# Kernel tuning notes

Hardware: AMD Instinct MI355X
Metric: run time of the kernel (lower is better)

Reference implementation:

```python
import math
import jax, jax.numpy as jnp
from jax import lax

D_MODEL = 1024
BATCH = 8
SEQ = 2048
DEPTH = 4
DEC_BATCH = 16
DEC_SEQ = 32
PAST_LEN = 4096

CHUNK = 64
Q_BLOCK = 128
N_A_LAYERS = DEPTH // 2
N_B_LAYERS = DEPTH - N_A_LAYERS
MIX_IN = 3 * D_MODEL // 4
MEM_HEADS = 4
MEM_HEAD_DIM = 64
MEM_WIDTH = MEM_HEADS * MEM_HEAD_DIM
N_MEM = 256
SSM_GROUP = 16
SSM_GROUPS = MIX_IN // SSM_GROUP
SSM_STATE = 64
MLA_HEADS = 12
NOPE_DIM = 64
ROPE_DIM = 32
V_DIM = 64
KV_LORA = 256
Q_LORA = MIX_IN
ROPE_BASE = 10000.0
MLA_SCALE = (NOPE_DIM + ROPE_DIM) ** -0.5
MEM_SCALE = MEM_HEAD_DIM ** -0.5
D_FF = 2816
CONV_W = 3
EPS = 1e-6
NEG_INF = -1e30


def rms_norm(x, g):
    xf = x.astype(jnp.float32)
    y = xf * lax.rsqrt(jnp.mean(xf * xf, axis=-1, keepdims=True) + EPS)
    return (y * g.astype(jnp.float32)).astype(x.dtype)


def rope_angles(pos):
    inv_freq = 1.0 / (ROPE_BASE ** (jnp.arange(0, ROPE_DIM, 2, dtype=jnp.float32) / ROPE_DIM))
    ang = pos.astype(jnp.float32)[:, None] * inv_freq[None, :]
    return jnp.cos(ang), jnp.sin(ang)


def apply_rope(x, cos, sin):
    shape = (cos.shape[0],) + (1,) * (x.ndim - 3) + (cos.shape[1],)
    c, s = cos.reshape(shape), sin.reshape(shape)
    xf = x.astype(jnp.float32)
    half = ROPE_DIM // 2
    x1, x2 = xf[..., :half], xf[..., half:]
    return jnp.concatenate([x1 * c - x2 * s, x2 * c + x1 * s], axis=-1).astype(x.dtype)


def conv_ffn(x, ctx, w_in, conv_w, conv_b, w_out):
    u = x @ w_in
    L = u.shape[1]
    padded = jnp.concatenate([ctx.astype(u.dtype), u], axis=1)
    y = sum((padded[:, k:k + L] * conv_w[k] for k in range(CONV_W)), conv_b)
    a, g = jnp.split(y, 2, axis=-1)
    return (jax.nn.silu(g) * a) @ w_out, padded[:, L:]


def _complex_affine_combine(e1, e2):
    a1r, a1i, b1r, b1i = e1
    a2r, a2i, b2r, b2i = e2
    return (a2r * a1r - a2i * a1i, a2r * a1i + a2i * a1r,
            a2r * b1r - a2i * b1i + b2r, a2r * b1i + a2i * b1r + b2i)


def s5_mixer(u, h0_re, h0_im, a_re, a_im, log_dt, b_re, b_im, c_re, c_im, d_skip, w_glu, b_glu):
    f32 = jnp.float32
    Bsz, L, _ = u.shape
    a_re, a_im = a_re.astype(f32), a_im.astype(f32)
    dt = jnp.exp(log_dt.astype(f32))[:, None]
    mag = jnp.exp(a_re * dt)
    lam_re, lam_im = mag * jnp.cos(a_im * dt), mag * jnp.sin(a_im * dt)
    den = a_re * a_re + a_im * a_im
    x_re = lam_re - 1.0
    f_re = (x_re * a_re + lam_im * a_im) / den
    f_im = (lam_im * a_re - x_re * a_im) / den
    b_re, b_im = b_re.astype(f32), b_im.astype(f32)
    bb_re = f_re[..., None] * b_re - f_im[..., None] * b_im
    bb_im = f_re[..., None] * b_im + f_im[..., None] * b_re
    ug = u.astype(f32).reshape(Bsz, L, SSM_GROUPS, SSM_GROUP)
    bu_re = jnp.einsum('blgc,gnc->blgn', ug, bb_re)
    bu_im = jnp.einsum('blgc,gnc->blgn', ug, bb_im)
    if h0_re is not None:
        h0_re, h0_im = h0_re.astype(f32), h0_im.astype(f32)
        bu_re = bu_re.at[:, 0].add(lam_re * h0_re - lam_im * h0_im)
        bu_im = bu_im.at[:, 0].add(lam_re * h0_im + lam_im * h0_re)
    lam_re_t = jnp.broadcast_to(lam_re, (1, L) + lam_re.shape)
    lam_im_t = jnp.broadcast_to(lam_im, (1, L) + lam_im.shape)
    _, _, h_re, h_im = lax.associative_scan(
        _complex_affine_combine, (lam_re_t, lam_im_t, bu_re, bu_im), axis=1)
    y = (jnp.einsum('blgn,gcn->blgc', h_re, c_re.astype(f32))
         - jnp.einsum('blgn,gcn->blgc', h_im, c_im.astype(f32)))
    y = y.reshape(Bsz, L, MIX_IN) + d_skip.astype(f32) * u.astype(f32)
    y = jax.nn.gelu(y).astype(u.dtype)
    out = y * jax.nn.sigmoid(y @ w_glu + b_glu)
    return out, h_re[:, -1], h_im[:, -1]


def memory_kv(mem, mem_norm_g, w_mem_kv, mem_k_norm_g):
    Bsz, M, _ = mem.shape
    m = rms_norm(mem[None], mem_norm_g[:, None, None, :])
    kv = jnp.einsum('lbmd,ldk->lbmk', m, w_mem_kv)
    k, v = jnp.split(kv, 2, axis=-1)
    k = rms_norm(k.reshape(DEPTH, Bsz, M, MEM_HEADS, MEM_HEAD_DIM), mem_k_norm_g[:, None, None, None, :])
    return k, v.reshape(DEPTH, Bsz, M, MEM_HEADS, MEM_HEAD_DIM)


def memory_attend(q, k, v):
    s = jnp.einsum('bqhd,bkhd->bhqk', q, k, preferred_element_type=jnp.float32) * MEM_SCALE
    p = jax.nn.softmax(s, axis=-1).astype(v.dtype)
    return jnp.einsum('bhqk,bkhd->bqhd', p, v)


def mla_attend(q_nope, q_rope, k_nope, k_rope, v, q_chunk, k_chunk):
    s = (jnp.einsum('bqhd,bkhd->bhqk', q_nope, k_nope, preferred_element_type=jnp.float32)
         + jnp.einsum('bqhd,bkd->bhqk', q_rope, k_rope, preferred_element_type=jnp.float32)) * MLA_SCALE
    s = jnp.where(k_chunk[None, :] <= q_chunk[:, None], s, NEG_INF)
    p = jax.nn.softmax(s, axis=-1).astype(v.dtype)
    return jnp.einsum('bhqk,bkhd->bqhd', p, v)


def mla_attention(q_nope, q_rope, k_nope, k_rope, v, q_pos, k_pos):
    q_chunk, k_chunk = q_pos // CHUNK, k_pos // CHUNK
    Bsz, L = q_nope.shape[:2]
    if L % Q_BLOCK != 0:
        return mla_attend(q_nope, q_rope, k_nope, k_rope, v, q_chunk, k_chunk)
    nb = L // Q_BLOCK

    def to_blocks(t):
        return jnp.moveaxis(t.reshape((Bsz, nb, Q_BLOCK) + t.shape[2:]), 1, 0)

    def one_block(args):
        qn, qr, qc = args
        return mla_attend(qn, qr, k_nope, k_rope, v, qc, k_chunk)

    o = lax.map(one_block, (to_blocks(q_nope), to_blocks(q_rope), q_chunk.reshape(nb, Q_BLOCK)))
    return jnp.moveaxis(o, 0, 1).reshape(Bsz, L, MLA_HEADS, V_DIM)


def trunk(x, mem_k, mem_v, ssm_h0_re, ssm_h0_im, conv_ctx, past_latent, past_krope,
          norm_mix_g, w_mix_in, w_mix_out, norm_ffn_g, w_ffn_in, ffn_conv_w, ffn_conv_b, w_ffn_out,
          mem_q_norm_g,
          ssm_a_re, ssm_a_im, ssm_log_dt, ssm_b_re, ssm_b_im, ssm_c_re, ssm_c_im, ssm_d, w_glu, b_glu,
          kv_norm_g, w_dkv, latent_norm_g, krope_norm_g, w_uk, w_uv, k_nope_norm_g,
          q_latent_norm_g, w_uq, q_nope_norm_g, q_rope_norm_g):
    Bsz, L, _ = x.shape
    past = 0 if past_latent is None else past_latent.shape[1]
    q_pos = past + jnp.arange(L, dtype=jnp.int32)
    cos, sin = rope_angles(q_pos)
    if conv_ctx is None:
        conv_ctx = jnp.zeros((DEPTH, Bsz, CONV_W - 1, 2 * D_FF), x.dtype)
    h = x
    ssm_re_out, ssm_im_out, conv_out = [], [], []
    for layer in range(DEPTH):
        z = rms_norm(h, norm_mix_g[layer]) @ w_mix_in[layer]
        z_mix, z_mem = z[..., :MIX_IN], z[..., MIX_IN:]
        mq = rms_norm(z_mem.reshape(Bsz, L, MEM_HEADS, MEM_HEAD_DIM), mem_q_norm_g[layer])
        mem_out = memory_attend(mq, mem_k[layer], mem_v[layer]).reshape(Bsz, L, MEM_WIDTH)
        if layer < N_A_LAYERS:
            i = layer
            mix_out, hr, hi = s5_mixer(
                z_mix,
                None if ssm_h0_re is None else ssm_h0_re[i],
                None if ssm_h0_im is None else ssm_h0_im[i],
                ssm_a_re[i], ssm_a_im[i], ssm_log_dt[i], ssm_b_re[i], ssm_b_im[i],
                ssm_c_re[i], ssm_c_im[i], ssm_d[i], w_glu[i], b_glu[i])
            ssm_re_out.append(hr)
            ssm_im_out.append(hi)
        else:
            if layer == N_A_LAYERS:
                ckv = rms_norm(h, kv_norm_g) @ w_dkv
                new_latent = rms_norm(ckv[..., :KV_LORA], latent_norm_g)
                new_krope = apply_rope(rms_norm(ckv[..., KV_LORA:], krope_norm_g), cos, sin)
                if past_latent is None:
                    latent_all, krope_all = new_latent, new_krope
                else:
                    latent_all = jnp.concatenate([past_latent.astype(new_latent.dtype), new_latent], axis=1)
                    krope_all = jnp.concatenate([past_krope.astype(new_krope.dtype), new_krope], axis=1)
                Lk = latent_all.shape[1]
                k_pos = jnp.arange(Lk, dtype=jnp.int32)
                k_nope = rms_norm((latent_all @ w_uk).reshape(Bsz, Lk, MLA_HEADS, NOPE_DIM), k_nope_norm_g)
                v_all = (latent_all @ w_uv).reshape(Bsz, Lk, MLA_HEADS, V_DIM)
            j = layer - N_A_LAYERS
            q = (rms_norm(z_mix, q_latent_norm_g[j]) @ w_uq[j]).reshape(Bsz, L, MLA_HEADS, NOPE_DIM + ROPE_DIM)
            q_nope = rms_norm(q[..., :NOPE_DIM], q_nope_norm_g[j])
            q_rope = apply_rope(rms_norm(q[..., NOPE_DIM:], q_rope_norm_g[j]), cos, sin)
            mix_out = mla_attention(q_nope, q_rope, k_nope, krope_all, v_all, q_pos, k_pos).reshape(Bsz, L, MIX_IN)
        h = h + jnp.concatenate([mix_out, mem_out], axis=-1) @ w_mix_out[layer]
        f, ctx = conv_ffn(rms_norm(h, norm_ffn_g[layer]), conv_ctx[layer], w_ffn_in[layer],
                          ffn_conv_w[layer], ffn_conv_b[layer], w_ffn_out[layer])
        conv_out.append(ctx)
        h = h + f
    return h, new_latent, new_krope, jnp.stack(ssm_re_out), jnp.stack(ssm_im_out), jnp.stack(conv_out)


def setup_inputs(seed: int = 0) -> dict:
    key = jax.random.key(seed)
    ks = iter(jax.random.split(key, 64))
    f32 = jnp.float32

    def nrm(shape, scale=1.0):
        return scale * jax.random.normal(next(ks), shape, f32)

    def gain(shape):
        return 1.0 + nrm(shape, 0.05)

    D = D_MODEL
    inp = {}
    inp["x_prompt"] = nrm((BATCH, SEQ, D))
    inp["x_sample"] = nrm((DEC_BATCH, DEC_SEQ, D))
    inp["cache_mla_latent"] = nrm((DEC_BATCH, PAST_LEN, KV_LORA))
    inp["cache_mla_krope"] = nrm((DEC_BATCH, PAST_LEN, ROPE_DIM))
    inp["cache_mem_k"] = nrm((DEPTH, DEC_BATCH, N_MEM, MEM_HEADS, MEM_HEAD_DIM))
# ... rest of the reference not shown
```

## Files before the change

### kernel.hip

```cpp
#include <hip/hip_runtime.h>
#include <hip/hip_cooperative_groups.h>
#include <cstdio>
#include <cstdint>
namespace cg = cooperative_groups;

#define DI __device__ __forceinline__
#define LAS __attribute__((address_space(3)))
typedef unsigned short bf16_t;
typedef short bf16x8 __attribute__((ext_vector_type(8)));
typedef float f32x4 __attribute__((ext_vector_type(4)));
typedef float f32x2 __attribute__((ext_vector_type(2)));
typedef float f32x16 __attribute__((ext_vector_type(16)));
typedef unsigned u32x4 __attribute__((ext_vector_type(4)));
typedef unsigned u32x2 __attribute__((ext_vector_type(2)));
typedef __bf16 bfv2 __attribute__((ext_vector_type(2)));

constexpr int DM = 1024, SEQ = 2048, NB = 8, MP = NB * SEQ, DB = 16, DS = 32, MS = DB * DS, MT = MP + MS;
constexpr int PAST = 4096, LKS = PAST + DS;
constexpr int NLAT = MP + DB * LKS;
constexpr int SHALF = 8 * LKS;
constexpr int FF = 2816, FH = 1408;
constexpr int NMEM = 256;
constexpr float EPS = 1e-6f;
constexpr float LOG2E = 1.4426950408889634f;
// ... 269 lines not shown
#undef PG8_SA
#undef PG8_SB
#undef PG8_STAGE
#undef PG8_LDA
#undef PG8_LDB
#undef PG8_MMA
#undef PG8_WAIT_V
#undef PG8_WAIT_L
#undef PG8_BAR
#undef PG8_SCHED
}
}

struct Frame {
    LAS unsigned char* lds;
    int tid, lane, wave, gw, ngw;
};
typedef const __attribute__((address_space(4))) Params* PP;
DI PP getp() { PP q = (PP)__builtin_amdgcn_kernarg_segment_ptr(); asm volatile("" : "+s"(q)); return q; }
#define IN(i) (getp()->in[i])
#define OUTP (getp()->out)
#define WSB(off) ((bf16_t*)(getp()->ws + (off)))
#define WSF(off) ((float*)(getp()->ws + (off)))

DI int map_row(int mode, int n0) {
    if (mode == 1) { const int tile = n0 >> 8, w = (n0 & 255) >> 6, bj = (n0 & 63) >> 5; return tile * 256 + 128 * bj + 32 * w; }
    if (mode == 2) { if (n0 < FF) { const int hf = n0 / FH; return hf * FF + (n0 - hf * FH); } const int c = n0 - FF; const int hf = c / FH; return hf * FF + FH + (c - hf * FH); }
    return n0;
}
DI void conv_weight(const Frame& F, const float* W, int ldw, int K, int N, const float* gain, bf16_t* WT, int mode) {
    LAS float* scr = (LAS float*)(F.lds + F.wave * 16384);
    const int nblk = N / 32, nitems = (K / 64) * nblk, lane = F.lane;
    for (int it = F.gw; it < nitems; it += F.ngw) {
        const int kb = it / nblk, nb = it - kb * nblk, k0 = kb * 64, n0 = nb * 32, drow0 = map_row(mode, n0);
#pragma unroll 8
        for (int i = 0; i < 32; ++i) { const int kk = 2 * i + (lane >> 5); const float gsc = gain ? gain[k0 + kk] : 1.f;
            scr[kk * 33 + (lane & 31)] = W[(size_t)(k0 + kk) * ldw + n0 + (lane & 31)] * gsc; }
        LDS_WAIT();
        const int c = lane & 7;
#pragma unroll
        for (int j = 0; j < 4; ++j) { const int n = (lane >> 3) + 8 * j; const LAS float* s = scr + (8 * c) * 33 + n;
            u32x4 o; o.x = pk2(s[0 * 33], s[1 * 33]); o.y = pk2(s[2 * 33], s[3 * 33]); o.z = pk2(s[4 * 33], s[5 * 33]); o.w = pk2(s[6 * 33], s[7 * 33]);
            *(u32x4*)(WT + (size_t)(drow0 + n) * K + k0 + 8 * c) = o; }
        LDS_WAIT();
    }
}
DI void conv_small_weights(const Frame& F, int l) {
    const int s = l & 1;
    conv_weight(F, IN(11) + (size_t)l * DM * DM, DM, DM, DM, IN(10) + l * DM, WSB(WS_WMIXIN + s * 2 * MiB), 0);
    conv_weight(F, IN(12) + (size_t)l * DM * DM, DM, DM, DM, nullptr, WSB(WS_WMIXOUT + s * 2 * MiB), 0);
    if (l < 2) conv_weight(F, IN(30) + (size_t)l * 768 * 768, 768, 768, 768, nullptr, WSB(WS_WGU + s * 2 * MiB), 0);
    else conv_weight(F, IN(40) + (size_t)(l - 2) * 768 * 1152, 1152, 768, 1152, IN(39) + (l - 2) * 768, WSB(WS_WGU + s * 2 * MiB), 0);
}
DI void conv_ffnin(const Frame& F, int l) { conv_weight(F, IN(14) + (size_t)l * DM * 2 * FF, 2 * FF, DM, 2 * FF, IN(13) + l * DM, WSB(WS_WFFNIN), 2); }
DI void conv_ffnout(const Frame& F, int l) { conv_weight(F, IN(17) + (size_t)l * FF * DM, DM, FF, DM, nullptr, WSB(WS_WFFNOUT), 0); }

DI void rows_x(const Frame& F) {
    float* h = OUTP + O_Y; bf16_t* hb = WSB(WS_HB); float* part = WSF(WS_PARTH);
    for (int row = F.gw; row < MT; row += F.ngw) {
        const float* src = row < MP ? IN(0) + (size_t)row * DM : IN(1) + (size_t)(row - MP) * DM;
        float ss = 0.f;
#pragma unroll
        for (int j = 0; j < 4; ++j) { const f32x4 v = *(const f32x4*)(src + j * 256 + F.lane * 4);
            ss += (v.x * v.x + v.y * v.y) + (v.z * v.z + v.w * v.w);
            *(f32x4*)(h + (size_t)row * DM + j * 256 + F.lane * 4) = v;
            u32x2 w; w.x = pk2(v.x, v.y); w.y = pk2(v.z, v.w); *(u32x2*)(hb + (size_t)row * DM + j * 256 + F.lane * 4) = w; }
        ss = wave_sum(ss);
        if (F.lane < 16) part[(size_t)row * 16 + F.lane] = F.lane == 0 ? ss : 0.f;
    }
}
DI void rows_mem(const Frame& F) {
    bf16_t* mb = WSB(WS_MEMB); float* rs = WSF(WS_RSMEM);
    for (int row = F.gw; row < NB * NMEM; row += F.ngw) {
        const float* src = IN(9) + (size_t)row * DM; float ss = 0.f;
#pragma unroll
        for (int j = 0; j < 4; ++j) { const f32x4 v = *(const f32x4*)(src + j * 256 + F.lane * 4);
            ss += (v.x * v.x + v.y * v.y) + (v.z * v.z + v.w * v.w);
            u32x2 w; w.x = pk2(v.x, v.y); w.y = pk2(v.z, v.w); *(u32x2*)(mb + (size_t)row * DM + j * 256 + F.lane * 4) = w; }
        ss = wave_sum(ss);
        if (F.lane == 0) rs[row] = __builtin_amdgcn_rsqf(ss * (1.f / DM) + EPS);
    }
}
DI void rows_cache(const Frame& F) {
    bf16_t* lat = WSB(WS_LAT); bf16_t* kr = WSB(WS_KR);
    for (int row = F.gw; row < DB * PAST; row += F.ngw) {
        const int b = row / PAST, p = row - b * PAST; const size_t drow = (size_t)MP + (size_t)b * LKS + p;
        const f32x4 v = *(const f32x4*)(IN(2) + (size_t)row * 256 + F.lane * 4);
        u32x2 w; w.x = pk2(v.x, v.y); w.y = pk2(v.z, v.w); *(u32x2*)(lat + drow * 256 + F.lane * 4) = w;
    }
    for (int r8 = F.gw; r8 < DB * PAST / 8; r8 += F.ngw) {
        const int row = r8 * 8 + (F.lane >> 3); const int b = row / PAST, p = row - b * PAST; const size_t drow = (size_t)MP + (size_t)b * LKS + p;
        const f32x4 v = *(const f32x4*)(IN(3) + (size_t)row * 32 + (F.lane & 7) * 4);
        u32x2 w; w.x = pk2(v.x, v.y); w.y = pk2(v.z, v.w); *(u32x2*)(kr + drow * 32 + (F.lane & 7) * 4) = w;
    }
}
DI void kv_finalize(const Frame& F) {
    const float* raw = WSF(WS_KVRAW); float* ok = OUTP + O_MEMK; float* ov = OUTP + O_MEMV;
    for (int it = F.gw; it < 4 * NB * NMEM; it += F.ngw) {
        const int l = it / (NB * NMEM), row = it - l * (NB * NMEM); const int c = F.lane * 4;
        const f32x4 k = *(const f32x4*)(raw + (size_t)row * 2048 + l * 512 + c);
        const f32x4 v = *(const f32x4*)(raw + (size_t)row * 2048 + l * 512 + 256 + c);
        float ss = (k.x * k.x + k.y * k.y) + (k.z * k.z + k.w * k.w);
        ss += __shfl_xor(ss, 1); ss += __shfl_xor(ss, 2); ss += __shfl_xor(ss, 4); ss += __shfl_xor(ss, 8);
        const float rn = __builtin_amdgcn_rsqf(ss * (1.f / 64.f) + EPS);
        const f32x4 gv = *(const f32x4*)(IN(21) + l * 64 + (c & 63));
        *(f32x4*)(ok + ((size_t)l * NB * NMEM + row) * 256 + c) = k * rn * gv;
        *(f32x4*)(ov + ((size_t)l * NB * NMEM + row) * 256 + c) = v;
    }
}

template <int PASS>
DI void s5_pass(const Frame& F, int l) {
    const int lane = F.lane, r = lane & 31, hh = lane >> 5, fr = lane & 15, fq = lane >> 4;
    const bf16_t* zb = WSB(WS_ZB); bf16_t* yb = WSB(WS_QB);
    LAS unsigned char* hs = F.lds + F.wave * 8704;
    const int NPI = NB * 48 * 16, NSI = DB * 48;
    const int tokoff = 16 * ((r >> 2) & 1) + (r & 3) + 4 * (r >> 3);
    for (int it = F.gw; it < NPI + NSI; it += F.ngw) {
        int b, g, st, nblk, rowb, nsub; const bool smp = it >= NPI; f32x2* s16;
        if (!smp) { b = it / (48 * 16); const int rem = it - b * 48 * 16; g = rem >> 4; st = rem & 15; nblk = 4; rowb = b * SEQ + st * 128; nsub = 128; s16 = (f32x2*)(getp()->ws + WS_S16P) + (size_t)b * 128 * 48 * 64; }
        else { const int i2 = it - NPI; b = i2 / 48; g = i2 - b * 48; st = 0; nblk = 1; rowb = MP + b * DS; nsub = 2; s16 = (f32x2*)(getp()->ws + WS_S16S) + (size_t)b * 2 * 48 * 64; }
        const int lg = l * 48 + g;
        const float dt = expf(IN(24)[lg]);
        float lre[2], lim[2]; bf16x8 bfrag[4];
#pragma unroll
        for (int ni = 0; ni < 2; ++ni) {
            const int n = r + 32 * ni;
            const float are = IN(22)[lg * 64 + n], aim = IN(23)[lg * 64 + n];
            const float mag = expf(are * dt); float sn, cs; sincos_ang(aim * dt, sn, cs);
            lre[ni] = mag * cs; lim[ni] = mag * sn;
            const float den = 1.f / (are * are + aim * aim), xre = lre[ni] - 1.f;
            const float fre = (xre * are + lim[ni] * aim) * den, fim = (lim[ni] * are - xre * aim) * den;
            const float* pbr = IN(25) + ((size_t)lg * 64 + n) * 16 + 8 * hh; const float* pbi = IN(26) + ((size_t)lg * 64 + n) * 16 + 8 * hh;
            const f32x4 br0 = *(const f32x4*)pbr, br1 = *(const f32x4*)(pbr + 4), bi0 = *(const f32x4*)pbi, bi1 = *(const f32x4*)(pbi + 4);
            float bre[8] = {br0.x, br0.y, br0.z, br0.w, br1.x, br1.y, br1.z, br1.w}, bim[8] = {bi0.x, bi0.y, bi0.z, bi0.w, bi1.x, bi1.y, bi1.z, bi1.w};
            float o1[8], o2[8];
#pragma unroll
            for (int j = 0; j < 8; ++j) { o1[j] = fre * bre[j] - fim * bim[j]; o2[j] = fre * bim[j] + fim * bre[j]; }
            bfrag[ni * 2] = pack8(o1); bfrag[ni * 2 + 1] = pack8(o2);
        }
        float sre[2] = {0.f, 0.f}, sim[2] = {0.f, 0.f};
        float l16re[2], l16im[2]; float hre[2] = {0.f, 0.f}, him[2] = {0.f, 0.f};
        bf16x8 cfrag[4];
        if (PASS == 2) {
#pragma unroll
            for (int ni = 0; ni < 2; ++ni) { float a = lre[ni], bq = lim[ni];
#pragma unroll
                for (int q = 0; q < 4; ++q) { const float t = a * a - bq * bq; bq = 2.f * a * bq; a = t; }
                l16re[ni] = a; l16im[ni] = bq; }
            if (smp) {
#pragma unroll
                for (int ni = 0; ni < 2; ++ni) { const size_t ix = (((size_t)l * DB + b) * 48 + g) * 64 + r + 32 * ni; hre[ni] = IN(6)[ix]; him[ni] = IN(7)[ix]; }
            }
            for (int j = 0; j < st * 8; ++j) {
#pragma unroll
                for (int ni = 0; ni < 2; ++ni) { const f32x2 sv = s16[((size_t)j * 48 + g) * 64 + r + 32 * ni];
                    const float t = l16re[ni] * hre[ni] - l16im[ni] * him[ni] + sv.x; him[ni] = l16re[ni] * him[ni] + l16im[ni] * hre[ni] + sv.y; hre[ni] = t; }
            }
#pragma unroll
            for (int ks = 0; ks < 4; ++ks) {
                const f32x4 cr = *(const f32x4*)(IN(27) + ((size_t)lg * 16 + fr) * 64 + 16 * ks + 4 * fq);
                const f32x4 ci = *(const f32x4*)(IN(28) + ((size_t)lg * 16 + fr) * 64 + 16 * ks + 4 * fq);
                float cc[8] = {cr.x, -ci.x, cr.y, -ci.y, cr.z, -ci.z, cr.w, -ci.w};
                cfrag[ks] = pack8(cc);
            }
        }
        for (int blk = 0; blk < nblk; ++blk) {
            const int row0 = rowb + blk * 32;
            const bf16x8 ua = *(const bf16x8*)(zb + (size_t)(row0 + tokoff) * DM + g * 16 + 8 * hh);
            f32x16 acc[4];
#pragma unroll
            for (int v = 0; v < 4; ++v) { f32x16 z;
#pragma unroll
                for (int i = 0; i < 16; ++i) z[i] = 0.f;
                acc[v] = __builtin_amdgcn_mfma_f32_32x32x16_bf16(ua, bfrag[v], z, 0, 0, 0); }
            if (PASS == 1) {
                sre[0] = sre[1] = sim[0] = sim[1] = 0.f;
#pragma unroll
                for (int i = 0; i < 16; ++i)
#pragma unroll
                    for (int ni = 0; ni < 2; ++ni) { const float t = lre[ni] * sre[ni] - lim[ni] * sim[ni] + acc[2 * ni][i]; sim[ni] = lre[ni] * sim[ni] + lim[ni] * sre[ni] + acc[2 * ni + 1][i]; sre[ni] = t; }
                const int sub = st * 8 + blk * 2 + hh;
#pragma unroll
                for (int ni = 0; ni < 2; ++ni) s16[((size_t)sub * 48 + g) * 64 + r + 32 * ni] = (f32x2){sre[ni], sim[ni]};
            } else {
                const int sub0 = st * 8 + blk * 2;
                f32x2 sv0[2], sv1[2];
#pragma unroll
                for (int ni = 0; ni < 2; ++ni) { sv0[ni] = s16[((size_t)sub0 * 48 + g) * 64 + r + 32 * ni]; sv1[ni] = s16[((size_t)(sub0 + 1) * 48 + g) * 64 + r + 32 * ni]; }
#pragma unroll
                for (int ni = 0; ni < 2; ++ni) {
                    const float m1re = l16re[ni] * hre[ni] - l16im[ni] * him[ni] + sv0[ni].x, m1im = l16re[ni] * him[ni] + l16im[ni] * hre[ni] + sv0[ni].y;
                    sre[ni] = hh ? m1re : hre[ni]; sim[ni] = hh ? m1im : him[ni];
                    hre[ni] = l16re[ni] * m1re - l16im[ni] * m1im + sv1[ni].x; him[ni] = l16re[ni] * m1im + l16im[ni] * m1re + sv1[ni].y;
                }
#pragma unroll
                for (int i = 0; i < 16; ++i)
#pragma unroll
                    for (int ni = 0; ni < 2; ++ni) { const float t = lre[ni] * sre[ni] - lim[ni] * sim[ni] + acc[2 * ni][i]; sim[ni] = lre[ni] * sim[ni] + lim[ni] * sre[ni] + acc[2 * ni + 1][i]; sre[ni] = t;
                        *(LAS unsigned*)(hs + (16 * hh + i) * 272 + (r + 32 * ni) * 4) = pk2(sre[ni], sim[ni]); }
                LDS_WAIT();
#pragma unroll
                for (int tb = 0; tb < 2; ++tb) {
                    f32x4 ya = {0.f, 0.f, 0.f, 0.f};
#pragma unroll
                    for (int ks = 0; ks < 4; ++ks) { const bf16x8 af = *(const LAS bf16x8*)(hs + (16 * tb + fr) * 272 + (32 * ks + 8 * fq) * 2);
                        ya = __builtin_amdgcn_mfma_f32_16x16x32_bf16(af, cfrag[ks], ya, 0, 0, 0); }
                    const float dsk = IN(29)[l * 768 + g * 16 + fr];
#pragma unroll
                    for (int j = 0; j < 4; ++j) {
                        const int row = row0 + 16 * tb + 4 * fq + j;
                        const float u = bf2f(zb[(size_t)row * DM + g * 16 + fr]);
                        const float y = ya[j] + dsk * u;
                        const float z2 = 1.5957691216f * (y + 0.044715f * y * y * y);
                        const float ge = y - y / (1.f + __expf(z2));
                        yb[(size_t)row * 768 + g * 16 + fr] = (bf16_t)(pk2(ge, 0.f) & 0xffffu);
                    }
                }
                LDS_WAIT();
                const bool lastblk = smp ? true : (st == 15 && blk == 3);
                if (lastblk && hh == 1) {
                    float* ore = OUTP + (smp ? O_SRES : O_SREP); float* oim = OUTP + (smp ? O_SIMS : O_SIMP);
                    const int nbt = smp ? DB : NB;
#pragma unroll
                    for (int ni = 0; ni < 2; ++ni) { const size_t ix = (((size_t)l * nbt + b) * 48 + g) * 64 + r + 32 * ni; ore[ix] = sre[ni]; oim[ix] = sim[ni]; }
                }
            }
        }
    }
}

struct AttnSrc {
    const bf16_t* kn; const bf16_t* kr; const bf16_t* vt; int ldv;
    const float* kf; const float* vf;
};
template <bool MLA>
DI void load_q(bf16x8 (&qf)[MLA ? 6 : 4], const bf16_t* qrow, const float* g_nope, const float* g_rope, float pos, float qscale, int hh) {
    float x[4][8]; float ss = 0.f;
#pragma unroll
    for (int s = 0; s < 4; ++s) { unpack8(*(const bf16x8*)(qrow + 16 * s + 8 * hh), x[s]);
#pragma unroll
        for (int j = 0; j < 8; ++j) ss += x[s][j] * x[s][j]; }
    ss += __shfl_xor(ss, 32);
    const float rn = __builtin_amdgcn_rsqf(ss * (1.f / 64.f) + EPS) * qscale;
#pragma unroll
    for (int s = 0; s < 4; ++s) { float o[8];
#pragma unroll
        for (int j = 0; j < 8; ++j) o[j] = x[s][j] * rn * g_nope[16 * s + 8 * hh + j];
        qf[s] = pack8(o); }
    if constexpr (MLA) {
        float x1[8], x2[8]; unpack8(*(const bf16x8*)(qrow + 64 + 8 * hh), x1); unpack8(*(const bf16x8*)(qrow + 80 + 8 * hh), x2);
        float s2 = 0.f;
#pragma unroll
        for (int j = 0; j < 8; ++j) s2 += x1[j] * x1[j] + x2[j] * x2[j];
        s2 += __shfl_xor(s2, 32);
        const float rr = __builtin_amdgcn_rsqf(s2 * (1.f / 32.f) + EPS);
        float o1[8], o2[8];
#pragma unroll
        for (int j = 0; j < 8; ++j) {
            const int i = 8 * hh + j;
            const float a1 = x1[j] * rr * g_rope[i], a2 = x2[j] * rr * g_rope[16 + i];
            const float invf = exp2f(-(float)i * 0.8304820237218406f);
            float sn, cs; sincos_ang(pos * invf, sn, cs);
            o1[j] = (a1 * cs - a2 * sn) * qscale; o2[j] = (a2 * cs + a1 * sn) * qscale;
        }
        qf[4] = pack8(o1); qf[5] = pack8(o2);
    }
}
template <bool MLA>
DI void attn_tiles(const bf16x8 (&qf)[MLA ? 6 : 4], const AttnSrc& S, int t0, int t1, float& m, float& l, f32x16 (&o)[2], int r, int hh) {
    constexpr int NS = MLA ? 6 : 4;
    for (int t = t0; t < t1; ++t) {
        const int key0 = t * 32;
        bf16x8 kfr[NS];
        if constexpr (MLA) {
#pragma unroll
            for (int s = 0; s < 4; ++s) kfr[s] = *(const bf16x8*)(S.kn + (size_t)(key0 + r) * 768 + 16 * s + 8 * hh);
#pragma unroll
            for (int s = 0; s < 2; ++s) kfr[4 + s] = *(const bf16x8*)(S.kr + (size_t)(key0 + r) * 32 + 16 * s + 8 * hh);
        } else {
#pragma unroll
            for (int s = 0; s < 4; ++s) { const float* pk = S.kf + (size_t)(key0 + r) * 256 + 16 * s + 8 * hh; const f32x4 a = *(const f32x4*)pk, b = *(const f32x4*)(pk + 4);
                float xx[8] = {a.x, a.y, a.z, a.w, b.x, b.y, b.z, b.w}; kfr[s] = pack8(xx); }
        }
        bf16x8 vfr[2][2];
        if constexpr (MLA) {
#pragma unroll
            for (int blk = 0; blk < 2; ++blk)
#pragma unroll
                for (int s = 0; s < 2; ++s) { const bf16_t* pv = S.vt + (size_t)(32 * blk + r) * S.ldv + key0 + 16 * s + 4 * hh;
                    const u32x2 lo = *(const u32x2*)pv, hi = *(const u32x2*)(pv + 8); u32x4 w = {lo.x, lo.y, hi.x, hi.y}; vfr[blk][s] = __builtin_bit_cast(bf16x8, w); }
        } else {
#pragma unroll
            for (int blk = 0; blk < 2; ++blk)
#pragma unroll
                for (int s = 0; s < 2; ++s) { float xx[8];
#pragma unroll
                    for (int j = 0; j < 8; ++j) { const int key = key0 + 16 * s + 8 * (j >> 2) + 4 * hh + (j & 3); xx[j] = S.vf[(size_t)key * 256 + 32 * blk + r]; }
                    vfr[blk][s] = pack8(xx); }
        }
        f32x16 st;
#pragma unroll
        for (int i = 0; i < 16; ++i) st[i] = 0.f;
#pragma unroll
        for (int s = 0; s < NS; ++s) st = __builtin_amdgcn_mfma_f32_32x32x16_bf16(kfr[s], qf[s], st, 0, 0, 0);
        float mt = st[0];
#pragma unroll
        for (int i = 1; i < 16; ++i) mt = fmaxf(mt, st[i]);
        mt = fmaxf(mt, __shfl_xor(mt, 32));
        const float mn = fmaxf(m, mt), alpha = exp2f(m - mn);
        m = mn;
        float ps = 0.f; float p[16];
#pragma unroll
        for (int i = 0; i < 16; ++i) { p[i] = exp2f(st[i] - mn); ps += p[i]; }
        l = l * alpha + ps;
#pragma unroll
        for (int blk = 0; blk < 2; ++blk)
#pragma unroll
            for (int i = 0; i < 16; ++i) o[blk][i] *= alpha;
        bf16x8 pf[2]; pf[0] = pack8(p); pf[1] = pack8(p + 8);
#pragma unroll
        for (int blk = 0; blk < 2; ++blk)
#pragma unroll
            for (int s = 0; s < 2; ++s) o[blk] = __builtin_amdgcn_mfma_f32_32x32x16_bf16(vfr[blk][s], pf[s], o[blk], 0, 0, 0);
    }
}
DI void attn_store(const f32x16 (&o)[2], float l, bf16_t* orow  , int hh) {
    const float inv = 1.f / (l + __shfl_xor(l, 32));
#pragma unroll
    for (int blk = 0; blk < 2; ++blk)
#pragma unroll
        for (int i4 = 0; i4 < 4; ++i4) { u32x2 w; w.x = pk2(o[blk][4 * i4] * inv, o[blk][4 * i4 + 1] * inv); w.y = pk2(o[blk][4 * i4 + 2] * inv, o[blk][4 * i4 + 3] * inv);
            *(u32x2*)(orow + 32 * blk + 8 * i4 + 4 * hh) = w; }
}
DI void zero_o(f32x16 (&o)[2]) {
#pragma unroll
    for (int blk = 0; blk < 2; ++blk)
#pragma unroll
        for (int i = 0; i < 16; ++i) o[blk][i] = 0.f;
}

DI void mem_attn(const Frame& F, int l) {
    const int r = F.lane & 31, hh = F.lane >> 5; bf16_t* zb = WSB(WS_ZB);
    const int NPI = NB * 4 * 64, NSI = DB * 4;
    for (int it = F.gw; it < NPI + NSI; it += F.ngw) {
        int h, row0; const float *kp, *vp;
        if (it < NPI) { const int b = it >> 8, rem = it & 255; h = rem >> 6; row0 = b * SEQ + (rem & 63) * 32;
            kp = OUTP + O_MEMK + ((size_t)l * NB + b) * NMEM * 256; vp = OUTP + O_MEMV + ((size_t)l * NB + b) * NMEM * 256; }
        else { const int i2 = it - NPI, b = i2 >> 2; h = i2 & 3; row0 = MP + b * DS;
            kp = IN(4) + ((size_t)l * DB + b) * NMEM * 256; vp = IN(5) + ((size_t)l * DB + b) * NMEM * 256; }
        bf16_t* qrow = zb + (size_t)(row0 + r) * DM + 768 + h * 64;
        bf16x8 qf[4]; load_q<false>(qf, qrow, IN(20) + l * 64, nullptr, 0.f, 0.125f * LOG2E, hh);
        AttnSrc S; S.kn = nullptr; S.kr = nullptr; S.vt = nullptr; S.ldv = 0; S.kf = kp + h * 64; S.vf = vp + h * 64;
        float m = -INFINITY, lsum = 0.f; f32x16 o[2]; zero_o(o);
        attn_tiles<false>(qf, S, 0, NMEM / 32, m, lsum, o, r, hh);
        attn_store(o, lsum, qrow, hh);
    }
}
constexpr float MLA_QS = 0.10206207261596577f * LOG2E;
DI void mla_prompt(const Frame& F, int j) {
    const int r = F.lane & 31, hh = F.lane >> 5; bf16_t* zb = WSB(WS_ZB); const bf16_t* qb = WSB(WS_QB);
    const int NI = NB * 12 * 64;
    for (int k = 0;; ++k) {
        const int it = k * F.ngw + ((k & 1) ? (F.ngw - 1 - F.gw) : F.gw);
        if (k * F.ngw >= NI) break;
        if (it >= NI) continue;
        const int qblk = 63 - it / 96, rem = it % 96, b = rem / 12, h = rem % 12;
        const int row0 = b * SEQ + qblk * 32;
        bf16x8 qf[6]; load_q<true>(qf, qb + (size_t)(row0 + r) * 1280 + h * 96, IN(41) + j * 64, IN(42) + j * 32, (float)(qblk * 32 + r), MLA_QS, hh);
        AttnSrc S; S.kn = WSB(WS_KNP) + (size_t)b * SEQ * 768 + h * 64; S.kr = WSB(WS_KR) + (size_t)b * SEQ * 32;
        S.vt = WSB(WS_VTP) + (size_t)h * 64 * MP + (size_t)b * SEQ; S.ldv = MP; S.kf = nullptr; S.vf = nullptr;
        float m = -INFINITY, lsum = 0.f; f32x16 o[2]; zero_o(o);
        attn_tiles<true>(qf, S, 0, 2 * ((qblk >> 1) + 1), m, lsum, o, r, hh);
        attn_store(o, lsum, zb + (size_t)(row0 + r) * DM + h * 64, hh);
    }
}
DI void mla_sample(const Frame& F, int j, int half) {
    const int r = F.lane & 31, hh = F.lane >> 5; bf16_t* zb = WSB(WS_ZB); const bf16_t* qb = WSB(WS_QB);
    LAS float* Os = (LAS float*)F.lds; LAS float* Ms = (LAS float*)(F.lds + 65536); LAS float* Ls = (LAS float*)(F.lds + 65536 + 1024);
    for (int it = blockIdx.x; it < 96; it += gridDim.x) {
        const int bl = it / 12, h = it % 12, b = half * 8 + bl; const int row0 = MP + b * DS;
        bf16x8 qf[6]; load_q<true>(qf, qb + (size_t)(row0 + r) * 1280 + h * 96, IN(41) + j * 64, IN(42) + j * 32, (float)(PAST + r), MLA_QS, hh);
        AttnSrc S; S.kn = WSB(WS_KNS) + (size_t)bl * LKS * 768 + h * 64; S.kr = WSB(WS_KR) + ((size_t)MP + (size_t)b * LKS) * 32;
        S.vt = WSB(WS_VTS) + (size_t)h * 64 * SHALF + (size_t)bl * LKS; S.ldv = SHALF; S.kf = nullptr; S.vf = nullptr;
        float m = -INFINITY, lsum = 0.f; f32x16 o[2]; zero_o(o);
        const int t0 = F.wave * 17, t1 = (t0 + 17) < 129 ? (t0 + 17) : 129;
        attn_tiles<true>(qf, S, t0, t1, m, lsum, o, r, hh);
        const float lt = lsum + __shfl_xor(lsum, 32);
        if (hh == 0) { Ms[F.wave * 32 + r] = m; Ls[F.wave * 32 + r] = lt; }
#pragma unroll
        for (int blk = 0; blk < 2; ++blk)
#pragma unroll
            for (int i = 0; i < 16; ++i) { const int dv = 32 * blk + (i & 3) + 8 * (i >> 2) + 4 * hh; Os[(F.wave * 64 + dv) * 32 + r] = o[blk][i]; }
        __syncthreads();
        {
            const int q = F.tid & 31, dg = F.tid >> 5;
            float M = Ms[q];
#pragma unroll
            for (int w = 1; w < 8; ++w) M = fmaxf(M, Ms[w * 32 + q]);
            float L = 0.f, acc[4] = {0.f, 0.f, 0.f, 0.f};
#pragma unroll
            for (int w = 0; w < 8; ++w) { const float f = exp2f(Ms[w * 32 + q] - M); L += Ls[w * 32 + q] * f;
#pragma unroll
                for (int d = 0; d < 4; ++d) acc[d] += Os[(w * 64 + dg * 4 + d) * 32 + q] * f; }
            const float inv = 1.f / L;
            u32x2 w2; w2.x = pk2(acc[0] * inv, acc[1] * inv); w2.y = pk2(acc[2] * inv, acc[3] * inv);
            *(u32x2*)(zb + (size_t)(row0 + q) * DM + h * 64 + dg * 4) = w2;
        }
        __syncthreads();
    }
}

DI void latent_rows(const Frame& F) {
    const float* ckv = WSF(WS_CKV); bf16_t* lat = WSB(WS_LAT); bf16_t* kr = WSB(WS_KR);
    for (int row = F.gw; row < MT; row += F.ngw) {
        size_t drow; float* olat; float* okr; float pos;
        if (row < MP) { drow = row; olat = OUTP + O_LATP + (size_t)row * 256; okr = OUTP + O_KRP + (size_t)row * 32; pos = (float)(row & (SEQ - 1)); }
        else { const int rs = row - MP, b = rs >> 5, t = rs & 31; drow = (size_t)MP + (size_t)b * LKS + PAST + t; olat = OUTP + O_LATS + (size_t)rs * 256; okr = OUTP + O_KRS + (size_t)rs * 32; pos = (float)(PAST + t); }
        const f32x4 v = *(const f32x4*)(ckv + (size_t)row * 512 + F.lane * 4);
        const float ss = wave_sum((v.x * v.x + v.y * v.y) + (v.z * v.z + v.w * v.w));
        const float rn = __builtin_amdgcn_rsqf(ss * (1.f / 256.f) + EPS);
        const f32x4 o = v * rn * *(const f32x4*)(IN(34) + F.lane * 4);
        *(f32x4*)(olat + F.lane * 4) = o;
        u32x2 w; w.x = pk2(o.x, o.y); w.y = pk2(o.z, o.w); *(u32x2*)(lat + drow * 256 + F.lane * 4) = w;
        const float kv = F.lane < 32 ? ckv[(size_t)row * 512 + 256 + (F.lane & 31)] : 0.f;
        const float s2 = wave_sum(kv * kv);
        const float xn = kv * __builtin_amdgcn_rsqf(s2 * (1.f / 32.f) + EPS) * IN(35)[F.lane & 31];
        const float other = __shfl_xor(xn, 16);
        const int i = F.lane & 15; const float invf = exp2f(-(float)i * 0.8304820237218406f);
        float sn, cs; sincos_ang(pos * invf, sn, cs);
        const float ro = (F.lane & 16) ? (xn * cs + other * sn) : (xn * cs - other * sn);
        if (F.lane < 32) { okr[F.lane] = ro; kr[drow * 32 + F.lane] = (bf16_t)(pk2(ro, 0.f) & 0xffffu); }
    }
}

DI void conv_ffn(const Frame& F, int l, int half) {
    const bf16_t* ub = WSB(WS_UB); bf16_t* act = WSB(WS_ACT);
    const float* cw = IN(15) + (size_t)l * 3 * 2 * FF; const float* cb = IN(16) + (size_t)l * 2 * FF;
    const int NG = FH / 8;
    const int total = MT * NG;
    for (int idx = blockIdx.x * 512 + F.tid; idx < total; idx += gridDim.x * 512) {
        const int row = idx / NG, c = (idx - row * NG) * 8;
        int t, L, b; const bool smp = row >= MP;
        if (!smp) { b = row >> 11; t = row & (SEQ - 1); L = SEQ; } else { const int rs = row - MP; b = rs >> 5; t = rs & 31; L = DS; }
        const int ca = half * FH + c, cgt = FF + half * FH + c;
        float ya[8], yg[8];
        { const f32x4 b0 = *(const f32x4*)(cb + ca), b1 = *(const f32x4*)(cb + ca + 4), g0 = *(const f32x4*)(cb + cgt), g1 = *(const f32x4*)(cb + cgt + 4);
          ya[0] = b0.x; ya[1] = b0.y; ya[2] = b0.z; ya[3] = b0.w; ya[4] = b1.x; ya[5] = b1.y; ya[6] = b1.z; ya[7] = b1.w;
          yg[0] = g0.x; yg[1] = g0.y; yg[2] = g0.z; yg[3] = g0.w; yg[4] = g1.x; yg[5] = g1.y; yg[6] = g1.z; yg[7] = g1.w; }
        float ua2[8], ug2[8];
#pragma unroll
        for (int k = 0; k < 3; ++k) {
            const int tt = t - 2 + k;
            float xa[8], xg[8];
            if (tt >= 0) { unpack8(*(const bf16x8*)(ub + (size_t)(row - 2 + k) * FF + c), xa); unpack8(*(const bf16x8*)(ub + (size_t)(row - 2 + k) * FF + FH + c), xg); }
            else if (smp) { const float* cx = IN(8) + (((size_t)l * DB + b) * 2 + (tt + 2)) * 2 * FF;
                const f32x4 a0 = *(const f32x4*)(cx + ca), a1 = *(const f32x4*)(cx + ca + 4), g0 = *(const f32x4*)(cx + cgt), g1 = *(const f32x4*)(cx + cgt + 4);
                xa[0] = a0.x; xa[1] = a0.y; xa[2] = a0.z; xa[3] = a0.w; xa[4] = a1.x; xa[5] = a1.y; xa[6] = a1.z; xa[7] = a1.w;
                xg[0] = g0.x; xg[1] = g0.y; xg[2] = g0.z; xg[3] = g0.w; xg[4] = g1.x; xg[5] = g1.y; xg[6] = g1.z; xg[7] = g1.w; }
            else {
#pragma unroll
                for (int q = 0; q < 8; ++q) { xa[q] = 0.f; xg[q] = 0.f; } }
            const f32x4 wa0 = *(const f32x4*)(cw + (size_t)k * 2 * FF + ca), wa1 = *(const f32x4*)(cw + (size_t)k * 2 * FF + ca + 4);
            const f32x4 wg0 = *(const f32x4*)(cw + (size_t)k * 2 * FF + cgt), wg1 = *(const f32x4*)(cw + (size_t)k * 2 * FF + cgt + 4);
            const float wa[8] = {wa0.x, wa0.y, wa0.z, wa0.w, wa1.x, wa1.y, wa1.z, wa1.w}, wg[8] = {wg0.x, wg0.y, wg0.z, wg0.w, wg1.x, wg1.y, wg1.z, wg1.w};
#pragma unroll
            for (int q = 0; q < 8; ++q) { ya[q] += wa[q] * xa[q]; yg[q] += wg[q] * xg[q]; if (k == 2) { ua2[q] = xa[q]; ug2[q] = xg[q]; } }
        }
        float o[8];
#pragma unroll
        for (int q = 0; q < 8; ++q) o[q] = ya[q] * yg[q] / (1.f + __expf(-yg[q]));
        *(bf16x8*)(act + (size_t)row * FH + c) = pack8(o);
        if (t >= L - 2) {
            float* cs = OUTP + (smp ? O_CONVS : O_CONVP) + (((size_t)l * (smp ? DB : NB) + b) * 2 + (t - (L - 2))) * 2 * FF;
            *(f32x4*)(cs + ca) = (f32x4){ua2[0], ua2[1], ua2[2], ua2[3]}; *(f32x4*)(cs + ca + 4) = (f32x4){ua2[4], ua2[5], ua2[6], ua2[7]};
            *(f32x4*)(cs + cgt) = (f32x4){ug2[0], ug2[1], ug2[2], ug2[3]}; *(f32x4*)(cs + cgt + 4) = (f32x4){ug2[4], ug2[5], ug2[6], ug2[7]};
        }
// ... 115 lines not shown
```

Before: 6.371 ms.

## Software-prefetch K/V tiles in attention and batch loads in SSM scan

The attention tile loop now loads the next K/V tile into registers before computing on the current one (double-buffering for MLA; for the memory path the next tile is loaded at the end of the iteration). The SSM scan kernel batches eight state-prefix loads ahead of the serial recurrence, preloads all input fragments for up to four row blocks, and hoists the skip-input and D-coefficient loads ahead of the MFMA/LDS section. The aim is to hide global-memory latency behind compute, at the cost of higher register pressure that may reduce occupancy.

```diff
diff --git a/kernel.hip b/kernel.hip
--- a/kernel.hip
+++ b/kernel.hip
@@ -445,10 +445,16 @@
 #pragma unroll
                 for (int ni = 0; ni < 2; ++ni) { const size_t ix = (((size_t)l * DB + b) * 48 + g) * 64 + r + 32 * ni; hre[ni] = IN(6)[ix]; him[ni] = IN(7)[ix]; }
             }
-            for (int j = 0; j < st * 8; ++j) {
-#pragma unroll
-                for (int ni = 0; ni < 2; ++ni) { const f32x2 sv = s16[((size_t)j * 48 + g) * 64 + r + 32 * ni];
-                    const float t = l16re[ni] * hre[ni] - l16im[ni] * him[ni] + sv.x; him[ni] = l16re[ni] * him[ni] + l16im[ni] * hre[ni] + sv.y; hre[ni] = t; }
+            for (int j0 = 0; j0 < st * 8; j0 += 8) {
+                f32x2 svb[8][2];
+#pragma unroll
+                for (int q = 0; q < 8; ++q)
+#pragma unroll
+                    for (int ni = 0; ni < 2; ++ni) svb[q][ni] = s16[((size_t)(j0 + q) * 48 + g) * 64 + r + 32 * ni];
+#pragma unroll
+                for (int q = 0; q < 8; ++q)
+#pragma unroll
+                    for (int ni = 0; ni < 2; ++ni) { const float t = l16re[ni] * hre[ni] - l16im[ni] * him[ni] + svb[q][ni].x; him[ni] = l16re[ni] * him[ni] + l16im[ni] * hre[ni] + svb[q][ni].y; hre[ni] = t; }
             }
 #pragma unroll
             for (int ks = 0; ks < 4; ++ks) {
@@ -458,9 +464,14 @@
                 cfrag[ks] = pack8(cc);
             }
         }
-        for (int blk = 0; blk < nblk; ++blk) {
+        bf16x8 uall[4];
+#pragma unroll
+        for (int blk = 0; blk < 4; ++blk) uall[blk] = *(const bf16x8*)(zb + (size_t)(rowb + (blk < nblk ? blk : 0) * 32 + tokoff) * DM + g * 16 + 8 * hh);
+#pragma unroll
+        for (int blk = 0; blk < 4; ++blk) {
+            if (blk >= nblk) break;
             const int row0 = rowb + blk * 32;
-            const bf16x8 ua = *(const bf16x8*)(zb + (size_t)(row0 + tokoff) * DM + g * 16 + 8 * hh);
+            const bf16x8 ua = uall[blk];
             f32x16 acc[4];
 #pragma unroll
             for (int v = 0; v < 4; ++v) { f32x16 z;
@@ -478,6 +489,12 @@
                 for (int ni = 0; ni < 2; ++ni) s16[((size_t)sub * 48 + g) * 64 + r + 32 * ni] = (f32x2){sre[ni], sim[ni]};
             } else {
                 const int sub0 = st * 8 + blk * 2;
+                float uval[2][4];
+#pragma unroll
+                for (int tb = 0; tb < 2; ++tb)
+#pragma unroll
+                    for (int j = 0; j < 4; ++j) uval[tb][j] = bf2f(zb[(size_t)(row0 + 16 * tb + 4 * fq + j) * DM + g * 16 + fr]);
+                const float dsk = IN(29)[l * 768 + g * 16 + fr];
                 f32x2 sv0[2], sv1[2];
 #pragma unroll
                 for (int ni = 0; ni < 2; ++ni) { sv0[ni] = s16[((size_t)sub0 * 48 + g) * 64 + r + 32 * ni]; sv1[ni] = s16[((size_t)(sub0 + 1) * 48 + g) * 64 + r + 32 * ni]; }
@@ -499,11 +516,10 @@
 #pragma unroll
                     for (int ks = 0; ks < 4; ++ks) { const bf16x8 af = *(const LAS bf16x8*)(hs + (16 * tb + fr) * 272 + (32 * ks + 8 * fq) * 2);
                         ya = __builtin_amdgcn_mfma_f32_16x16x32_bf16(af, cfrag[ks], ya, 0, 0, 0); }
-                    const float dsk = IN(29)[l * 768 + g * 16 + fr];
 #pragma unroll
                     for (int j = 0; j < 4; ++j) {
                         const int row = row0 + 16 * tb + 4 * fq + j;
-                        const float u = bf2f(zb[(size_t)row * DM + g * 16 + fr]);
+                        const float u = uval[tb][j];
                         const float y = ya[j] + dsk * u;
                         const float z2 = 1.5957691216f * (y + 0.044715f * y * y * y);
                         const float ge = y - y / (1.f + __expf(z2));
@@ -561,37 +577,38 @@
     }
 }
 template <bool MLA>
+DI void attn_loadkv(const AttnSrc& S, int key0, bf16x8 (&kfr)[MLA ? 6 : 4], bf16x8 (&vfr)[2][2], int r, int hh) {
+    if constexpr (MLA) {
+#pragma unroll
+        for (int s = 0; s < 4; ++s) kfr[s] = *(const bf16x8*)(S.kn + (size_t)(key0 + r) * 768 + 16 * s + 8 * hh);
+#pragma unroll
+        for (int s = 0; s < 2; ++s) kfr[4 + s] = *(const bf16x8*)(S.kr + (size_t)(key0 + r) * 32 + 16 * s + 8 * hh);
+#pragma unroll
+        for (int blk = 0; blk < 2; ++blk)
+#pragma unroll
+            for (int s = 0; s < 2; ++s) { const bf16_t* pv = S.vt + (size_t)(32 * blk + r) * S.ldv + key0 + 16 * s + 4 * hh;
+                const u32x2 lo = *(const u32x2*)pv, hi = *(const u32x2*)(pv + 8); u32x4 w = {lo.x, lo.y, hi.x, hi.y}; vfr[blk][s] = __builtin_bit_cast(bf16x8, w); }
+    } else {
+#pragma unroll
+        for (int s = 0; s < 4; ++s) { const float* pk = S.kf + (size_t)(key0 + r) * 256 + 16 * s + 8 * hh; const f32x4 a = *(const f32x4*)pk, b = *(const f32x4*)(pk + 4);
+            float xx[8] = {a.x, a.y, a.z, a.w, b.x, b.y, b.z, b.w}; kfr[s] = pack8(xx); }
+#pragma unroll
+        for (int blk = 0; blk < 2; ++blk)
+#pragma unroll
+            for (int s = 0; s < 2; ++s) { float xx[8];
+#pragma unroll
+                for (int j = 0; j < 8; ++j) { const int key = key0 + 16 * s + 8 * (j >> 2) + 4 * hh + (j & 3); xx[j] = S.vf[(size_t)key * 256 + 32 * blk + r]; }
+                vfr[blk][s] = pack8(xx); }
+    }
+}
+template <bool MLA>
 DI void attn_tiles(const bf16x8 (&qf)[MLA ? 6 : 4], const AttnSrc& S, int t0, int t1, float& m, float& l, f32x16 (&o)[2], int r, int hh) {
     constexpr int NS = MLA ? 6 : 4;
+    bf16x8 kfr[NS], vfr[2][2];
+    attn_loadkv<MLA>(S, t0 * 32, kfr, vfr, r, hh);
     for (int t = t0; t < t1; ++t) {
-        const int key0 = t * 32;
-        bf16x8 kfr[NS];
-        if constexpr (MLA) {
-#pragma unroll
-            for (int s = 0; s < 4; ++s) kfr[s] = *(const bf16x8*)(S.kn + (size_t)(key0 + r) * 768 + 16 * s + 8 * hh);
-#pragma unroll
-            for (int s = 0; s < 2; ++s) kfr[4 + s] = *(const bf16x8*)(S.kr + (size_t)(key0 + r) * 32 + 16 * s + 8 * hh);
-        } else {
-#pragma unroll
-            for (int s = 0; s < 4; ++s) { const float* pk = S.kf + (size_t)(key0 + r) * 256 + 16 * s + 8 * hh; const f32x4 a = *(const f32x4*)pk, b = *(const f32x4*)(pk + 4);
-                float xx[8] = {a.x, a.y, a.z, a.w, b.x, b.y, b.z, b.w}; kfr[s] = pack8(xx); }
-        }
-        bf16x8 vfr[2][2];
-        if constexpr (MLA) {
-#pragma unroll
-            for (int blk = 0; blk < 2; ++blk)
-#pragma unroll
-                for (int s = 0; s < 2; ++s) { const bf16_t* pv = S.vt + (size_t)(32 * blk + r) * S.ldv + key0 + 16 * s + 4 * hh;
-                    const u32x2 lo = *(const u32x2*)pv, hi = *(const u32x2*)(pv + 8); u32x4 w = {lo.x, lo.y, hi.x, hi.y}; vfr[blk][s] = __builtin_bit_cast(bf16x8, w); }
-        } else {
-#pragma unroll
-            for (int blk = 0; blk < 2; ++blk)
-#pragma unroll
-                for (int s = 0; s < 2; ++s) { float xx[8];
-#pragma unroll
-                    for (int j = 0; j < 8; ++j) { const int key = key0 + 16 * s + 8 * (j >> 2) + 4 * hh + (j & 3); xx[j] = S.vf[(size_t)key * 256 + 32 * blk + r]; }
-                    vfr[blk][s] = pack8(xx); }
-        }
+        bf16x8 kn_[NS], vn_[2][2];
+        if constexpr (MLA) { const int tn = (t + 1 < t1) ? t + 1 : t; attn_loadkv<MLA>(S, tn * 32, kn_, vn_, r, hh); }
         f32x16 st;
 #pragma unroll
         for (int i = 0; i < 16; ++i) st[i] = 0.f;
@@ -616,6 +633,14 @@
         for (int blk = 0; blk < 2; ++blk)
 #pragma unroll
             for (int s = 0; s < 2; ++s) o[blk] = __builtin_amdgcn_mfma_f32_32x32x16_bf16(vfr[blk][s], pf[s], o[blk], 0, 0, 0);
+        if constexpr (MLA) {
+#pragma unroll
+            for (int s = 0; s < NS; ++s) kfr[s] = kn_[s];
+#pragma unroll
+            for (int blk = 0; blk < 2; ++blk)
+#pragma unroll
+                for (int s = 0; s < 2; ++s) vfr[blk][s] = vn_[blk][s];
+        } else { if (t + 1 < t1) attn_loadkv<MLA>(S, (t + 1) * 32, kfr, vfr, r, hh); }
     }
 }
 DI void attn_store(const f32x16 (&o)[2], float l, bf16_t* orow  , int hh) {
```

New measurement: 6.301 ms. No clear change (-1.1%).
